# Kernel optimization log

Hardware: AMD Instinct MI355X
Metric: run time of the kernel (lower is better)

Reference implementation:

```python
import jax
import jax.numpy as jnp
from jax import lax
import numpy as np

D_MODEL = 2048
BATCH = 4
SEQ = 4096
DEPTH = 2

GRID_W = 64
CTX_LEN = 256
MIX_WIDTH = D_MODEL

RET_WIDTH = D_MODEL // 4
RET_HEAD_DIM = 128
RET_HEADS = RET_WIDTH // RET_HEAD_DIM
RET_CHUNK = 128
RET_GN_EPS = 1e-5

MLA_WIDTH = D_MODEL // 2
MLA_V = 128
MLA_HEADS = MLA_WIDTH // MLA_V
MLA_NOPE = 128
MLA_ROPE = 64
Q_LORA = D_MODEL // 4
KV_LORA = D_MODEL // 8
ATTN_BLOCK = 128
ROPE_BASE = 10000.0
MLA_SCALE = (MLA_NOPE + MLA_ROPE) ** -0.5

RWKV_WIDTH = D_MODEL // 4
RWKV_HEAD = 64
RWKV_HEADS = RWKV_WIDTH // RWKV_HEAD
RWKV_LORA = 64
RWKV_FEAT = 3 * RWKV_WIDTH + 4 * RWKV_LORA
RWKV_GN_EPS = 64e-5

IN_WIDTHS = (RET_WIDTH, RET_WIDTH, RET_WIDTH, RET_WIDTH,
             Q_LORA, KV_LORA, MLA_ROPE, MLA_WIDTH,
             RWKV_FEAT, RWKV_WIDTH)
N_IN = sum(IN_WIDTHS)

ALPHA = (2 * DEPTH) ** 0.25
OUT_INIT = (8 * DEPTH) ** -0.25
LN_EPS = 1e-5
RMS_EPS = 1e-6
F32 = jnp.float32


def split_cols(p, widths):
    out, start = [], 0
    for w in widths:
        out.append(p[..., start:start + w])
        start += w
    return out


def layer_norm(x, g, b, eps=LN_EPS):
    xf = x.astype(F32)
    mu = jnp.mean(xf, -1, keepdims=True)
    var = jnp.mean(jnp.square(xf - mu), -1, keepdims=True)
    return ((xf - mu) * lax.rsqrt(var + eps)).astype(x.dtype) * g + b


def rms_norm(x, g, eps=RMS_EPS):
    xf = x.astype(F32)
    return (xf * lax.rsqrt(jnp.mean(jnp.square(xf), -1, keepdims=True) + eps)).astype(x.dtype) * g


def head_group_norm(y, g, n_heads, eps):
    shp = y.shape
    yh = y.reshape(shp[:-1] + (n_heads, shp[-1] // n_heads)).astype(F32)
    mu = jnp.mean(yh, -1, keepdims=True)
    var = jnp.mean(jnp.square(yh - mu), -1, keepdims=True)
    return ((yh - mu) * lax.rsqrt(var + eps)).reshape(shp).astype(y.dtype) * g


def axial_rope(x, row, col):
    nf = MLA_ROPE // 4
    inv = ROPE_BASE ** (-jnp.arange(nf, dtype=F32) / nf)
    extra = (1,) * (x.ndim - 3)

    def rot(xh, pos):
        ang = pos.astype(F32)[:, None] * inv[None, :]
        ang = ang.reshape((ang.shape[0],) + extra + (nf,))
        cos, sin = jnp.cos(ang).astype(x.dtype), jnp.sin(ang).astype(x.dtype)
        x1, x2 = xh[..., :nf], xh[..., nf:]
        return jnp.concatenate([x1 * cos - x2 * sin, x2 * cos + x1 * sin], -1)

    half = MLA_ROPE // 2
    return jnp.concatenate([rot(x[..., :half], row), rot(x[..., half:], col)], -1)


def bidir_concat(a_ctx, a_lat):
    fwd = jnp.concatenate([a_ctx, a_lat], axis=1)
    bwd = jnp.concatenate([jnp.flip(a_ctx, 1), jnp.flip(a_lat, 1)], axis=1)
    return jnp.stack([fwd, bwd], 0)


def bidir_merge(y, n_ctx):
    y_ctx = y[0, :, :n_ctx] + jnp.flip(y[1, :, :n_ctx], 1)
    y_lat = y[0, :, n_ctx:] + jnp.flip(y[1, :, n_ctx:], 1)
    return y_ctx, y_lat


def centred_shift(p, mu):
    prev = jnp.pad(p[:, :-1], ((0, 0), (1, 0), (0, 0)))
    nxt = jnp.pad(p[:, 1:], ((0, 0), (0, 1), (0, 0)))
    return p + mu[0] * (prev - p) + mu[1] * (nxt - p)


def retention_bidir(q, k, v, decay_logit):
    out_dtype = q.dtype
    q, k, v = (t.astype(F32) for t in (q, k, v))
    n_dir, bsz, length, n_h, dh = q.shape
    C = RET_CHUNK
    nc = length // C
    k = k * dh ** -0.5
    q, k, v = (t.reshape(n_dir, bsz, nc, C, n_h, dh) for t in (q, k, v))
    log_g = jax.nn.log_sigmoid(decay_logit.astype(F32))
    i = jnp.arange(C, dtype=F32)
    rel = i[:, None] - i[None, :]
    dmask = jnp.where(rel >= 0, jnp.exp(jnp.maximum(rel, 0.0)[None, None] * log_g[:, :, None, None]), 0.0)
    s = jnp.einsum('dbnihe,dbnjhe->dbnhij', q, k) * dmask[:, None, None]
    intra = jnp.einsum('dbnhij,dbnjhe->dbnihe', s, v)
    zeta = jnp.exp((C - 1 - i)[None, :] * log_g[:, :, None])
    xi = jnp.exp((i + 1)[None, :] * log_g[:, :, None])
    u = jnp.einsum('dbnjhk,dhj,dbnjhv->ndbhkv', k, zeta, v)
    g_chunk = jnp.exp(C * log_g)[:, None, :, None, None]

    def step(state, u_n):
        return state * g_chunk + u_n, state

    _, s_prev = lax.scan(step, jnp.zeros(u.shape[1:], F32), u)
    cross = jnp.einsum('dbnihk,dhi,ndbhkv->dbnihv', q, xi, s_prev)
    return (intra + cross).reshape(n_dir, bsz, length, n_h * dh).astype(out_dtype)


def mla_attend(q_nope, q_rope, k_nope, k_rope, v):
    s = jnp.einsum('bqhd,bkhd->bhqk', q_nope, k_nope) + jnp.einsum('bqhr,bkr->bhqk', q_rope, k_rope)
    p = jax.nn.softmax(s.astype(F32) * MLA_SCALE, axis=-1).astype(v.dtype)
    return jnp.einsum('bhqk,bkhd->bqhd', p, v)


def rwkv7_bidir(r, k, v, w_lora, a_lora, w0, w2, a0, a2, k_k, k_a):
    out_dtype = r.dtype
    r, k, v, w_lora, a_lora = (t.astype(F32) for t in (r, k, v, w_lora, a_lora))
    n_dir, bsz, length, width = r.shape
    w_in_d = jnp.stack([w_lora[0, ..., :RWKV_LORA], w_lora[1, ..., RWKV_LORA:]])
    a_in_d = jnp.stack([a_lora[0, ..., :RWKV_LORA], a_lora[1, ..., RWKV_LORA:]])
    w_log = -jax.nn.softplus(-(w0[:, None, None] + jnp.einsum('dblr,drc->dblc', jnp.tanh(w_in_d), w2))) - 0.5
    decay = jnp.exp(-jnp.exp(w_log))
    a_rate = jax.nn.sigmoid(a0[:, None, None] + jnp.einsum('dblr,drc->dblc', a_in_d, a2))
    heads = lambda t: t.reshape(n_dir, bsz, length, RWKV_HEADS, RWKV_HEAD)
    kk = heads(k * k_k)
    kk = kk / jnp.maximum(jnp.sqrt(jnp.sum(jnp.square(kk), -1, keepdims=True)), 1e-12)
    k_eff = k * (1.0 + (a_rate - 1.0) * k_a)
    xs = tuple(jnp.moveaxis(t, 2, 0) for t in
               (heads(r), heads(decay), heads(k_eff), heads(v), -kk, kk * heads(a_rate)))

    def step(state, inp):
        r_t, w_t, k_t, v_t, a_t, b_t = inp
        sa = jnp.einsum('dbhvk,dbhk->dbhv', state, a_t)
        state = state * w_t[..., None, :] + sa[..., :, None] * b_t[..., None, :] + v_t[..., :, None] * k_t[..., None, :]
        return state, jnp.einsum('dbhvk,dbhk->dbhv', state, r_t)

    state0 = jnp.zeros((n_dir, bsz, RWKV_HEADS, RWKV_HEAD, RWKV_HEAD), F32)
    _, y = lax.scan(step, state0, xs)
    return jnp.moveaxis(y, 0, 2).reshape(n_dir, bsz, length, width).astype(out_dtype)


def mix_layer(x_lat, x_ctx, c, c_ctx, row, col, need_ctx, w_ada, b_ada, w_in, ret_decay_logit, ret_gn_g,
              mla_q_norm_g, mla_w_uq, mla_kv_norm_g, mla_w_ukv, rwkv_shift_mu, rwkv_w0, rwkv_w2, rwkv_a0,
              rwkv_a2, rwkv_k_k, rwkv_k_a, rwkv_r_k, rwkv_gn_g, w_out, ln_g, ln_b):
    bsz, n_lat = x_lat.shape[:2]
    n_ctx = x_ctx.shape[1]
    shift, scale, gate = jnp.split(jax.nn.silu(c) @ w_ada + b_ada, 3, axis=-1)
    shift_c, scale_c, gate_c = jnp.split(jax.nn.silu(c_ctx) @ w_ada + b_ada, 3, axis=-1)
    h_lat = x_lat * (1.0 + scale[:, None]) + shift[:, None]
    h_ctx = x_ctx * (1.0 + scale_c) + shift_c
    p_lat = split_cols(h_lat @ w_in, IN_WIDTHS)
    p_ctx = split_cols(h_ctx @ w_in, IN_WIDTHS)

    ret_seq = [bidir_concat(p_ctx[j], p_lat[j]).reshape(2, bsz, n_ctx + n_lat, RET_HEADS, RET_HEAD_DIM)
               for j in range(3)]
    ret_c, ret_l = bidir_merge(retention_bidir(ret_seq[0], ret_seq[1], ret_seq[2], ret_decay_logit), n_ctx)

    def ret_out(y, g):
        return head_group_norm(y, ret_gn_g, RET_HEADS, RET_GN_EPS) * jax.nn.silu(g)

    def q_heads(cq):
        q = (rms_norm(cq, mla_q_norm_g) @ mla_w_uq).reshape(cq.shape[:2] + (MLA_HEADS, MLA_NOPE + MLA_ROPE))
        return q[..., :MLA_NOPE], q[..., MLA_NOPE:]

    def kv_heads(ckv):
        kv = (rms_norm(ckv, mla_kv_norm_g) @ mla_w_ukv).reshape(ckv.shape[:2] + (MLA_HEADS, MLA_NOPE + MLA_V))
        return kv[..., :MLA_NOPE], kv[..., MLA_NOPE:]

    kn_c, v_c = kv_heads(p_ctx[5])
    kr_c = p_ctx[6]
    kn_l, v_l = kv_heads(p_lat[5])
    kr_l = axial_rope(p_lat[6], row, col)
    kn_all = jnp.concatenate([kn_c, kn_l], 1)
    kr_all = jnp.concatenate([kr_c, kr_l], 1)
    v_all = jnp.concatenate([v_c, v_l], 1)
    qn_l, qr_l = q_heads(p_lat[4])
    qr_l = axial_rope(qr_l, row, col)
    n_blk = n_lat // ATTN_BLOCK

    def to_blocks(t):
        return jnp.moveaxis(t.reshape((bsz, n_blk, ATTN_BLOCK) + t.shape[2:]), 1, 0)

    mla_l = lax.map(lambda qb: mla_attend(qb[0], qb[1], kn_all, kr_all, v_all), (to_blocks(qn_l), to_blocks(qr_l)))
    mla_l = jnp.moveaxis(mla_l, 0, 1).reshape(bsz, n_lat, MLA_WIDTH)

    feat_c = centred_shift(p_ctx[8], rwkv_shift_mu)
    feat_l = centred_shift(p_lat[8], rwkv_shift_mu)
    rw_seq = split_cols(bidir_concat(feat_c, feat_l), (RWKV_WIDTH,) * 3 + (2 * RWKV_LORA,) * 2)
    rw_c, rw_l = bidir_merge(rwkv7_bidir(rw_seq[0], rw_seq[1], rw_seq[2], rw_seq[3], rw_seq[4], rwkv_w0, rwkv_w2,
                                         rwkv_a0, rwkv_a2, rwkv_k_k, rwkv_k_a), n_ctx)

    def rwkv_out(y, feat, g):
        r_, k_, v_ = split_cols(feat, (RWKV_WIDTH,) * 3)
        shp = r_.shape[:-1] + (RWKV_HEADS, RWKV_HEAD)
        bonus = jnp.sum((r_ * k_).reshape(shp) * rwkv_r_k, -1, keepdims=True) * v_.reshape(shp)
        return (head_group_norm(y, rwkv_gn_g, RWKV_HEADS, RWKV_GN_EPS) + bonus.reshape(r_.shape)) * jax.nn.silu(g)

    def merge(ret_y, mla_y, rw_y, p, feat):
        return jnp.concatenate([ret_out(ret_y, p[3]), mla_y * jax.nn.silu(p[7]), rwkv_out(rw_y, feat, p[9])], -1) @ w_out

    x_lat_new = layer_norm(ALPHA * x_lat + gate[:, None] * merge(ret_l, mla_l, rw_l, p_lat, feat_l), ln_g, ln_b)
    if not need_ctx:
        return x_lat_new, x_ctx
    qn_c, qr_c = q_heads(p_ctx[4])
    mla_c = mla_attend(qn_c, qr_c, kn_c, kr_c, v_c).reshape(bsz, n_ctx, MLA_WIDTH)
    x_ctx_new = layer_norm(ALPHA * x_ctx + gate_c * merge(ret_c, mla_c, rw_c, p_ctx, feat_c), ln_g, ln_b)
# ... rest of the reference not shown
```

## Files before the change

### kernel.hip

```cpp
#include <hip/hip_runtime.h>
#include <hip/hip_cooperative_groups.h>
#include <cstdio>
namespace cg = cooperative_groups;

#define DI __device__ __forceinline__
typedef unsigned short u16;
using bf16x8 = __attribute__((ext_vector_type(8))) short;
using s16x4 = __attribute__((ext_vector_type(4))) short;
using f32x16 = __attribute__((ext_vector_type(16))) float;
using f32x4 = __attribute__((ext_vector_type(4))) float;
using u32x4 = __attribute__((ext_vector_type(4))) unsigned;
using u32x2 = __attribute__((ext_vector_type(2))) unsigned;
using f32x2 = __attribute__((ext_vector_type(2))) float;
#define MFMA(a, b, c) __builtin_amdgcn_mfma_f32_32x32x16_bf16((a), (b), (c), 0, 0, 0)

constexpr int DM = 2048, NIN = 6208, NLAT = 16384, NTOK = 17408, LPOS = 4352;
constexpr int NTHR = 512;
constexpr size_t LDS_BYTES = 143360;
constexpr float ALPHA = 1.4142135623730951f;
constexpr float QSCALE = 0.07216878364870323f * 1.4426950408889634f;

struct KP {
  const float *x, *c, *ctx, *c_ctx, *w_ada, *b_ada, *w_in, *ret_logit, *ret_gn, *q_g, *w_uq, *kv_g, *w_ukv, *mu, *w0, *w2, *a0,
      *a2, *k_k, *k_a, *r_k, *rw_gn, *w_out, *ln_g, *ln_b;
  float* out;
  u16 *P, *H, *Q, *Kn, *Vt, *Kr, *Yret, *Yrw, *WinT, *WuqT, *WukvT, *WoutT, *W2T, *A2T;
  float *X1c, *mod;
  unsigned* cnt;
};

DI int otid() { int t = threadIdx.x; asm volatile("" : "+v"(t)); return t; }
DI int obid() { int t = blockIdx.x; asm volatile("" : "+s"(t)); return t; }
template <int CTRL> DI float dppf(float v) {
  return __builtin_bit_cast(float, __builtin_amdgcn_update_dpp(0, __builtin_bit_cast(int, v), CTRL, 0xf, 0xf, true));
}
DI float sum8(float x) { x += dppf<0xB1>(x); x += dppf<0x4E>(x); x += dppf<0x141>(x); return x; }
DI float sum16(float x) { x += dppf<0xB1>(x); x += dppf<0x4E>(x); x += dppf<0x141>(x); x += dppf<0x140>(x); return x; }
DI float bf2f(u16 v) { return __uint_as_float(((unsigned)v) << 16); }
DI float bflo(unsigned v) { return __uint_as_float(v << 16); }
DI float bfhi(unsigned v) { return __uint_as_float(v & 0xffff0000u); }
DI u16 f2bf(float a) { __bf16 r = (__bf16)a; return __builtin_bit_cast(u16, r); }
DI unsigned pk2(float a, float b) {
  typedef __bf16 bf2 __attribute__((ext_vector_type(2)));
  typedef float f2 __attribute__((ext_vector_type(2)));
  f2 v = {a, b};
  bf2 r = __builtin_convertvector(v, bf2);
  return __builtin_bit_cast(unsigned, r);
}
DI int crow(int reg, int h) { return (reg & 3) + 8 * (reg >> 2) + 4 * h; }
DI float silu(float x) { return x / (1.f + __expf(-x)); }
DI void unpack8(const bf16x8& v, float* f) {
  u32x4 u = __builtin_bit_cast(u32x4, v);
#pragma unroll
  for (int i = 0; i < 4; ++i) { f[2 * i] = bflo(u[i]); f[2 * i + 1] = bfhi(u[i]); }
}
DI bf16x8 pack8(const float* f) {
  u32x4 u;
#pragma unroll
  for (int i = 0; i < 4; ++i) u[i] = pk2(f[2 * i], f[2 * i + 1]);
  return __builtin_bit_cast(bf16x8, u);
}
DI bf16x8 ld8(const u16* p) { return *(const bf16x8*)p; }
DI bf16x8 zero8() { bf16x8 z = {0, 0, 0, 0, 0, 0, 0, 0}; return z; }
DI f32x16 zero16() { f32x16 z; for (int i = 0; i < 16; ++i) z[i] = 0.f; return z; }
DI s16x4 trread(const u16* p) {
  return __builtin_amdgcn_ds_read_tr16_b64_v4i16((s16x4 __attribute__((address_space(3)))*)(p));
}
DI bf16x8 cat4(s16x4 lo, s16x4 hi) { return __builtin_shufflevector(lo, hi, 0, 1, 2, 3, 4, 5, 6, 7); }
DI void rope_cs(int pos, int i, float& cs, float& sn) {
  float inv = exp2f(-(float)i * (13.287712379549449f / 16.f));
  float rev = (float)pos * inv * 0.15915494309189535f;
  rev -= floorf(rev);
  cs = __builtin_amdgcn_cosf(rev);
  sn = __builtin_amdgcn_sinf(rev);
}

DI void transpose_item(const float* src, u16* dst, int K, int N, int kt, int nt, char* smem) {
  float* tile = (float*)smem;
  const int tid = otid();
  __syncthreads();
  {
    const int kk = tid >> 4, n4 = tid & 15;
#pragma unroll
    for (int i = 0; i < 2; ++i) {
      const int k = kk + 32 * i;
      f32x4 v = *(const f32x4*)(src + (size_t)(kt * 64 + k) * N + nt * 64 + n4 * 4);
      tile[k * 65 + n4 * 4 + 0] = v[0]; tile[k * 65 + n4 * 4 + 1] = v[1];
      tile[k * 65 + n4 * 4 + 2] = v[2]; tile[k * 65 + n4 * 4 + 3] = v[3];
    }
  }
  __syncthreads();
  {
    const int n = tid >> 3, k8 = tid & 7;
    float f[8];
#pragma unroll
    for (int j = 0; j < 8; ++j) f[j] = tile[(k8 * 8 + j) * 65 + n];
    *(bf16x8*)(dst + (size_t)(nt * 64 + n) * K + kt * 64 + k8 * 8) = pack8(f);
  }
}

DI void convert_weights(const KP& p, int layer, char* smem) {
  const int n_in = 32 * 97, n_uq = 8 * 24, n_ukv = 4 * 32, n_out = 32 * 32, n_lora = 8;
  const int total = n_in + n_uq + n_ukv + n_out + 4 * n_lora;
  for (int it = obid(); it < total; it += gridDim.x) {
    int i = it;
    if (i < n_in) { transpose_item(p.w_in + (size_t)layer * DM * NIN, p.WinT, DM, NIN, i / 97, i % 97, smem); continue; }
    i -= n_in;
    if (i < n_uq) { transpose_item(p.w_uq + (size_t)layer * 512 * 1536, p.WuqT, 512, 1536, i / 24, i % 24, smem); continue; }
    i -= n_uq;
    if (i < n_ukv) { transpose_item(p.w_ukv + (size_t)layer * 256 * 2048, p.WukvT, 256, 2048, i / 32, i % 32, smem); continue; }
    i -= n_ukv;
    if (i < n_out) { transpose_item(p.w_out + (size_t)layer * DM * DM, p.WoutT, DM, DM, i / 32, i % 32, smem); continue; }
    i -= n_out;
    {
      const int which = i / (2 * n_lora), r = i % (2 * n_lora), d = r / n_lora, nt = r % n_lora;
      const float* src = (which ? p.a2 : p.w2) + ((size_t)layer * 2 + d) * 64 * 512;
      u16* dst = (which ? p.A2T : p.W2T) + (size_t)d * 512 * 64;
      transpose_item(src, dst, 64, 512, 0, nt, smem);
    }
  }
}

DI void mod_phase(const KP& p, char* smem) {
  float* sc = (float*)smem;
  float* red = sc + 5 * 2048;
  const int tid = otid();
  __syncthreads();
  for (int i = tid; i < 5 * 2048; i += NTHR) {
    float v = i < 4 * 2048 ? p.c[i] : p.c_ctx[i - 4 * 2048];
    sc[i] = silu(v);
  }
  __syncthreads();
  const int kg = tid >> 5, col = tid & 31;
  for (int it = obid(); it < 384; it += gridDim.x) {
    const int layer = it / 192, j = (it % 192) * 32 + col;
    const float* w = p.w_ada + (size_t)layer * DM * 6144 + j;
    float acc[5] = {0.f, 0.f, 0.f, 0.f, 0.f};
    for (int k = kg * 128; k < kg * 128 + 128; ++k) {
      float wv = w[(size_t)k * 6144];
#pragma unroll
      for (int r = 0; r < 5; ++r) acc[r] += sc[r * 2048 + k] * wv;
    }
#pragma unroll
    for (int r = 0; r < 5; ++r) red[(kg * 5 + r) * 32 + col] = acc[r];
    __syncthreads();
    if (tid < 160) {
      const int r = tid >> 5;
      float s = p.b_ada[(size_t)layer * 6144 + j];
      for (int g = 0; g < 16; ++g) s += red[(g * 5 + r) * 32 + col];
      p.mod[((size_t)layer * 5 + r) * 6144 + j] = s;
    }
    __syncthreads();
  }
}

DI void h0_phase(const KP& p) {
  const int lane = otid() & 63, w = otid() >> 6;
  for (int row = obid() * 8 + w; row < NTOK; row += gridDim.x * 8) {
    const float* src = row < NLAT ? p.x + (size_t)row * DM : p.ctx + (size_t)(row - NLAT) * DM;
    const int bb = row < NLAT ? (row >> 12) : 4;
    const float* md = p.mod + (size_t)bb * 6144;
#pragma unroll
    for (int i = 0; i < 8; ++i) {
      const int c = (i * 64 + lane) * 4;
      f32x4 v = *(const f32x4*)(src + c), sh = *(const f32x4*)(md + c), scl = *(const f32x4*)(md + 2048 + c);
      u32x2 o;
      o[0] = pk2(v[0] * (1.f + scl[0]) + sh[0], v[1] * (1.f + scl[1]) + sh[1]);
      o[1] = pk2(v[2] * (1.f + scl[2]) + sh[2], v[3] * (1.f + scl[3]) + sh[3]);
      *(u32x2*)(p.H + (size_t)row * DM + c) = o;
    }
  }
}

DI void gemm_tile(const KP& p, int mode, int layer, int m0, int n0, char* smem) {
  u16* As = (u16*)smem;
  u16* Bs = As + 256 * 72;
  float* rs = (float*)(Bs + 128 * 72);
  const int tid = otid(), lane = tid & 63, w = tid >> 6, wm = w >> 1, wn = w & 1, l31 = lane & 31, h = lane >> 5;
  const u16* A; const u16* Bt; const float* gv = nullptr; int lda, K, N;
  if (mode == 0) { A = p.H; lda = DM; K = DM; N = NIN; Bt = p.WinT; }
  else if (mode == 1) { A = p.P + 2048; lda = NIN; K = 512; N = 1536; Bt = p.WuqT; gv = p.q_g + layer * 512; }
  else if (mode == 2) { A = p.P + 2560; lda = NIN; K = 256; N = 2048; Bt = p.WukvT; gv = p.kv_g + layer * 256; }
  else { A = p.H; lda = DM; K = DM; N = DM; Bt = p.WoutT; }
  const bool xf = (mode == 1 || mode == 2);
  __syncthreads();
  if (xf) {
    const int r = tid >> 1, part = tid & 1;
    const u16* src = A + (size_t)(m0 + r) * lda + part * (K >> 1);
    float ss = 0.f;
    for (int i = 0; i < (K >> 1); i += 8) {
      float f[8]; unpack8(ld8(src + i), f);
#pragma unroll
      for (int j = 0; j < 8; ++j) ss += f[j] * f[j];
    }
    ss += __shfl_xor(ss, 1);
    if (!part) rs[r] = rsqrtf(ss / (float)K + 1e-6f);
    __syncthreads();
  }
  f32x16 acc[2][2];
#pragma unroll
  for (int i = 0; i < 2; ++i)
#pragma unroll
    for (int j = 0; j < 2; ++j) acc[i][j] = zero16();
  bf16x8 ra[4], rb[2];
  const int arow = tid >> 3, ac = tid & 7;
  auto loadg = [&](int k0) {
#pragma unroll
    for (int i = 0; i < 4; ++i) {
      const int row = arow + 64 * i;
      bf16x8 v = ld8(A + (size_t)(m0 + row) * lda + k0 + ac * 8);
      if (xf) {
        float f[8]; unpack8(v, f);
        const float s = rs[row];
        f32x4 g0 = *(const f32x4*)(gv + k0 + ac * 8), g1 = *(const f32x4*)(gv + k0 + ac * 8 + 4);
#pragma unroll
        for (int j = 0; j < 4; ++j) { f[j] *= s * g0[j]; f[4 + j] *= s * g1[j]; }
        v = pack8(f);
      }
      ra[i] = v;
    }
#pragma unroll
    for (int i = 0; i < 2; ++i) {
      int nrow = n0 + arow + 64 * i;
      nrow = nrow < N ? nrow : N - 1;
      rb[i] = ld8(Bt + (size_t)nrow * K + k0 + ac * 8);
    }
  };
  loadg(0);
  for (int k0 = 0; k0 < K; k0 += 64) {
    __syncthreads();
#pragma unroll
    for (int i = 0; i < 4; ++i) *(bf16x8*)(As + (arow + 64 * i) * 72 + ac * 8) = ra[i];
#pragma unroll
    for (int i = 0; i < 2; ++i) *(bf16x8*)(Bs + (arow + 64 * i) * 72 + ac * 8) = rb[i];
    __syncthreads();
    if (k0 + 64 < K) loadg(k0 + 64);
#pragma unroll
    for (int ks = 0; ks < 4; ++ks) {
      bf16x8 a0 = ld8(As + (wm * 64 + l31) * 72 + ks * 16 + h * 8);
      bf16x8 a1 = ld8(As + (wm * 64 + 32 + l31) * 72 + ks * 16 + h * 8);
      bf16x8 b0 = ld8(Bs + (wn * 64 + l31) * 72 + ks * 16 + h * 8);
      bf16x8 b1 = ld8(Bs + (wn * 64 + 32 + l31) * 72 + ks * 16 + h * 8);
      acc[0][0] = MFMA(a0, b0, acc[0][0]);
      acc[0][1] = MFMA(a0, b1, acc[0][1]);
      acc[1][0] = MFMA(a1, b0, acc[1][0]);
      acc[1][1] = MFMA(a1, b1, acc[1][1]);
    }
  }
#pragma unroll
  for (int mi = 0; mi < 2; ++mi)
#pragma unroll
    for (int ni = 0; ni < 2; ++ni) {
      const int cb = n0 + wn * 64 + ni * 32;
      if (cb >= N) continue;
      const int col = cb + l31;
      const int rb0 = m0 + wm * 64 + mi * 32;
      const f32x16& a = acc[mi][ni];
      if (mode == 0) {
#pragma unroll
        for (int r = 0; r < 16; ++r) p.P[(size_t)(rb0 + crow(r, h)) * NIN + col] = f2bf(a[r]);
      } else if (mode == 1) {
        const int dd = cb % 192;
        const bool rope = (dd >= 128) && (rb0 < NLAT);
        const int part = (dd - 128) >> 5;
#pragma unroll
        for (int r = 0; r < 16; ++r) {
          const int row = rb0 + crow(r, h);
          float v = a[r] * QSCALE;
          if (rope) {
            const int t = row & 4095;
            const int pos = part ? (t & 63) : (t >> 6);
            float cs, sn; rope_cs(pos, l31 & 15, cs, sn);
            const float pr = __shfl_xor(v, 16);
            v = (l31 < 16) ? (v * cs - pr * sn) : (v * cs + pr * sn);
          }
          p.Q[(size_t)row * 1536 + col] = f2bf(v);
        }
      } else if (mode == 2) {
        const int head = col >> 8, dd = col & 255;
#pragma unroll
        for (int g = 0; g < 4; ++g) {
          const int row = rb0 + 8 * g + 4 * h;
          int b, pos;
          if (row < NLAT) { b = row >> 12; pos = 256 + (row & 4095); } else { b = (row - NLAT) >> 8; pos = (row - NLAT) & 255; }
          if (dd < 128) {
#pragma unroll
            for (int j = 0; j < 4; ++j) p.Kn[((size_t)(b * 8 + head) * LPOS + pos + j) * 128 + dd] = f2bf(a[4 * g + j]);
          } else {
            u32x2 o; o[0] = pk2(a[4 * g], a[4 * g + 1]); o[1] = pk2(a[4 * g + 2], a[4 * g + 3]);
            *(u32x2*)(p.Vt + ((size_t)(b * 8 + head) * 128 + (dd - 128)) * LPOS + pos) = o;
          }
        }
      } else {
#pragma unroll
        for (int r = 0; r < 16; ++r) {
          const int row = rb0 + crow(r, h);
          const int bb = row < NLAT ? (row >> 12) : 4;
          const float gate = p.mod[((size_t)layer * 5 + bb) * 6144 + 4096 + col];
          float xv;
          float* dst;
          if (row < NLAT) {
            dst = p.out + (size_t)row * DM + col;
            xv = layer == 0 ? p.x[(size_t)row * DM + col] : *dst;
          } else {
            dst = p.X1c + (size_t)(row - NLAT) * DM + col;
            xv = p.ctx[(size_t)(row - NLAT) * DM + col];
          }
          *dst = ALPHA * xv + gate * a[r];
        }
      }
    }
}

DI void krope_item(const KP& p, int it) {
  const int tid = otid(), tok = tid >> 6, dim = tid & 63;
  const int row = it * 8 + tok;
  const u16* src = p.P + (size_t)row * NIN + 2816;
  float v = bf2f(src[dim]);
  int b, pos;
  if (row < NLAT) {
    const float pr = bf2f(src[dim ^ 16]);
    const int t = row & 4095, part = dim >> 5;
    const int ps = part ? (t & 63) : (t >> 6);
    float cs, sn; rope_cs(ps, dim & 15, cs, sn);
    v = ((dim & 31) < 16) ? (v * cs - pr * sn) : (v * cs + pr * sn);
    b = row >> 12; pos = 256 + t;
  } else { b = (row - NLAT) >> 8; pos = (row - NLAT) & 255; }
  p.Kr[((size_t)b * LPOS + pos) * 64 + dim] = f2bf(v);
}

DI void attn_item(const KP& p, int qrow0, int b, int hd, int nkeys, char* smem) {
  constexpr int STG = 64 * 200 + 128 * 72;
  u16* base = (u16*)smem;
  const int tid = otid(), lane = tid & 63, w = tid >> 6, l31 = lane & 31, h = lane >> 5;
  const int qrow = qrow0 + 32 * w + l31;
  bf16x8 qf[12];
  {
    const u16* qp = p.Q + (size_t)qrow * 1536 + hd * 192 + 8 * h;
#pragma unroll
    for (int ks = 0; ks < 12; ++ks) qf[ks] = ld8(qp + 16 * ks);
  }
  f32x16 o[4];
#pragma unroll
  for (int i = 0; i < 4; ++i) o[i] = zero16();
  float m = -1e30f, lsum = 0.f;
  const u16* kn = p.Kn + (size_t)(b * 8 + hd) * LPOS * 128;
  const u16* kr = p.Kr + (size_t)b * LPOS * 64;
  const u16* vt = p.Vt + (size_t)(b * 8 + hd) * 128 * LPOS;
  int kkey[3], kc[3];
#pragma unroll
  for (int i = 0; i < 3; ++i) { const int idx = tid + NTHR * i; kkey[i] = idx / 24; kc[i] = idx % 24; }
  bf16x8 rk[3], rv[2];
  auto loadg = [&](int kt0) {
#pragma unroll
    for (int i = 0; i < 3; ++i) {
      const u16* src = kc[i] < 16 ? kn + (size_t)(kt0 + kkey[i]) * 128 + kc[i] * 8 : kr + (size_t)(kt0 + kkey[i]) * 64 + (kc[i] - 16) * 8;
      rk[i] = ld8(src);
    }
#pragma unroll
    for (int i = 0; i < 2; ++i) {
      const int idx = tid + NTHR * i, dd = idx >> 3, c = idx & 7;
      rv[i] = ld8(vt + (size_t)dd * LPOS + kt0 + c * 8);
    }
  };
  auto stage = [&](int buf) {
    u16* Ksm = base + buf * STG;
    u16* Vsm = Ksm + 64 * 200;
#pragma unroll
    for (int i = 0; i < 3; ++i) *(bf16x8*)(Ksm + kkey[i] * 200 + kc[i] * 8) = rk[i];
#pragma unroll
    for (int i = 0; i < 2; ++i) {
      const int idx = tid + NTHR * i, dd = idx >> 3, c = idx & 7;
      u32x4 u = __builtin_bit_cast(u32x4, rv[i]);
      u32x2 lo = {u[0], u[1]}, hi = {u[2], u[3]};
      u16* dst = Vsm + dd * 72 + 16 * (c >> 1) + 4 * (c & 1);
      *(u32x2*)dst = lo;
      *(u32x2*)(dst + 8) = hi;
    }
  };
  __syncthreads();
  loadg(0);
  stage(0);
  __syncthreads();
  const int ntile = nkeys >> 6;
  for (int t = 0; t < ntile; ++t) {
    const u16* Ksm = base + (t & 1) * STG;
    const u16* Vsm = Ksm + 64 * 200;
    if (t + 1 < ntile) loadg((t + 1) * 64);
    f32x16 s[2];
#pragma unroll
    for (int kt = 0; kt < 2; ++kt) {
      s[kt] = zero16();
#pragma unroll
      for (int ks = 0; ks < 12; ++ks) {
        bf16x8 a = ld8(Ksm + (kt * 32 + l31) * 200 + ks * 16 + h * 8);
        s[kt] = MFMA(a, qf[ks], s[kt]);
        if ((ks & 3) == 3) asm volatile("" ::: "memory");
      }
    }
    float mx = s[0][0];
#pragma unroll
    for (int r = 0; r < 16; ++r) { mx = fmaxf(mx, s[0][r]); mx = fmaxf(mx, s[1][r]); }
    mx = fmaxf(mx, __shfl_xor(mx, 32));
    const float mnew = fmaxf(m, mx);
    const float alpha = __builtin_amdgcn_exp2f(m - mnew);
    m = mnew;
    float ps = 0.f;
#pragma unroll
    for (int kt = 0; kt < 2; ++kt)
// ... 324 lines not shown
            float sa1 = (S1[0] * R[3][0] + S1[1] * R[3][1]) + (S1[2] * R[3][2] + S1[3] * R[3][3]);
            sa0 = sum16(sa0); sa1 = sum16(sa1);
            float y0 = 0.f, y1 = 0.f;
#pragma unroll
            for (int k = 0; k < 4; ++k) {
              S0[k] = S0[k] * R[1][k] + (sa0 * R[4][k] + vv[0] * R[2][k]);
              S1[k] = S1[k] * R[1][k] + (sa1 * R[4][k] + vv[1] * R[2][k]);
              y0 += S0[k] * R[0][k]; y1 += S1[k] * R[0][k];
            }
            y0 = sum16(y0); y1 = sum16(y1);
            if (kq == 0) *(unsigned*)(yp + (size_t)i * 512) = pk2(y0, y1);
          };
          ldstep(s0, A, va);
          for (int s = s0; s < s1; s += 2) {
            ldstep(s + 1, Bq, vb);
            step(A, va, s);
            if (s + 2 < s1) ldstep(s + 2, A, va);
            step(Bq, vb, s + 1);
          }
        }
        __syncthreads();
      }
    }
  }
}

DI void merge_phase(const KP& p, int layer, int M) {
  const int lane = otid() & 63, w = otid() >> 6;
  const float* mu0 = p.mu + (size_t)layer * 2 * 1792;
  const float* mu1 = mu0 + 1792;
  for (int row = obid() * 8 + w; row < M; row += gridDim.x * 8) {
    const int ch0 = lane * 8;
    {
      float y0[8], y1[8], y[8];
      unpack8(ld8(p.Yret + (size_t)row * 512 + ch0), y0);
      unpack8(ld8(p.Yret + ((size_t)NTOK + row) * 512 + ch0), y1);
      float s = 0.f;
#pragma unroll
      for (int j = 0; j < 8; ++j) { y[j] = y0[j] + y1[j]; s += y[j]; }
      s += __shfl_xor(s, 1); s += __shfl_xor(s, 2); s += __shfl_xor(s, 4); s += __shfl_xor(s, 8);
      const float mean = s * (1.f / 128.f);
      float v = 0.f;
#pragma unroll
      for (int j = 0; j < 8; ++j) { const float dlt = y[j] - mean; v += dlt * dlt; }
      v += __shfl_xor(v, 1); v += __shfl_xor(v, 2); v += __shfl_xor(v, 4); v += __shfl_xor(v, 8);
      const float rstd = rsqrtf(v * (1.f / 128.f) + 1e-5f);
      float gt[8], o[8];
      unpack8(ld8(p.P + (size_t)row * NIN + 1536 + ch0), gt);
#pragma unroll
      for (int j = 0; j < 8; ++j) o[j] = (y[j] - mean) * rstd * p.ret_gn[layer * 512 + ch0 + j] * silu(gt[j]);
      *(bf16x8*)(p.H + (size_t)row * DM + ch0) = pack8(o);
    }
    {
      float y0[8], y1[8], y[8];
      unpack8(ld8(p.Yrw + (size_t)row * 512 + ch0), y0);
      unpack8(ld8(p.Yrw + ((size_t)NTOK + row) * 512 + ch0), y1);
      float s = 0.f;
#pragma unroll
      for (int j = 0; j < 8; ++j) { y[j] = y0[j] + y1[j]; s += y[j]; }
      s += __shfl_xor(s, 1); s += __shfl_xor(s, 2); s += __shfl_xor(s, 4);
      const float mean = s * (1.f / 64.f);
      float v = 0.f;
#pragma unroll
      for (int j = 0; j < 8; ++j) { const float dlt = y[j] - mean; v += dlt * dlt; }
      v += __shfl_xor(v, 1); v += __shfl_xor(v, 2); v += __shfl_xor(v, 4);
      const float rstd = rsqrtf(v * (1.f / 64.f) + 64e-5f);
      int o, len;
      if (row < NLAT) { o = row & 4095; len = 4096; } else { o = (row - NLAT) & 255; len = 256; }
      float f[3][8];
#pragma unroll
      for (int g = 0; g < 3; ++g) {
        const int col = 3904 + 512 * g + ch0;
        const u16* src = p.P + (size_t)row * NIN + col;
        float cur[8], prv[8], nxt[8];
        unpack8(ld8(src), cur);
        if (o > 0) unpack8(ld8(src - NIN), prv); else { for (int j = 0; j < 8; ++j) prv[j] = 0.f; }
        if (o < len - 1) unpack8(ld8(src + NIN), nxt); else { for (int j = 0; j < 8; ++j) nxt[j] = 0.f; }
#pragma unroll
        for (int j = 0; j < 8; ++j) {
          const float m0v = mu0[col - 3904 + j], m1v = mu1[col - 3904 + j];
          f[g][j] = cur[j] + m0v * (prv[j] - cur[j]) + m1v * (nxt[j] - cur[j]);
        }
      }
      float rk = 0.f;
#pragma unroll
      for (int j = 0; j < 8; ++j) rk += f[0][j] * f[1][j] * p.r_k[layer * 512 + ch0 + j];
      rk += __shfl_xor(rk, 1); rk += __shfl_xor(rk, 2); rk += __shfl_xor(rk, 4);
      float gt[8], ov[8];
      unpack8(ld8(p.P + (size_t)row * NIN + 5696 + ch0), gt);
#pragma unroll
      for (int j = 0; j < 8; ++j)
        ov[j] = ((y[j] - mean) * rstd * p.rw_gn[layer * 512 + ch0 + j] + rk * f[2][j]) * silu(gt[j]);
      *(bf16x8*)(p.H + (size_t)row * DM + 1536 + ch0) = pack8(ov);
    }
  }
}

DI void ln_phase(const KP& p, int layer, int M) {
  const int lane = otid() & 63, w = otid() >> 6;
  const float* g = p.ln_g + layer * DM;
  const float* bb_ = p.ln_b + layer * DM;
  for (int row = obid() * 8 + w; row < M; row += gridDim.x * 8) {
    float* ptr = row < NLAT ? p.out + (size_t)row * DM : p.X1c + (size_t)(row - NLAT) * DM;
    f32x4 v[8];
    float s = 0.f;
#pragma unroll
    for (int i = 0; i < 8; ++i) { v[i] = *(const f32x4*)(ptr + (i * 64 + lane) * 4); s += v[i][0] + v[i][1] + v[i][2] + v[i][3]; }
#pragma unroll
    for (int o = 1; o < 64; o <<= 1) s += __shfl_xor(s, o);
    const float mean = s * (1.f / 2048.f);
    float q = 0.f;
#pragma unroll
    for (int i = 0; i < 8; ++i)
#pragma unroll
      for (int j = 0; j < 4; ++j) { const float dlt = v[i][j] - mean; q += dlt * dlt; }
#pragma unroll
    for (int o = 1; o < 64; o <<= 1) q += __shfl_xor(q, o);
    const float rstd = rsqrtf(q * (1.f / 2048.f) + 1e-5f);
    const int bidx = row < NLAT ? (row >> 12) : 4;
    const float* md = p.mod + ((size_t)5 + bidx) * 6144;
#pragma unroll
    for (int i = 0; i < 8; ++i) {
      const int c = (i * 64 + lane) * 4;
      f32x4 gg = *(const f32x4*)(g + c), bbv = *(const f32x4*)(bb_ + c), y;
#pragma unroll
      for (int j = 0; j < 4; ++j) y[j] = (v[i][j] - mean) * rstd * gg[j] + bbv[j];
      *(f32x4*)(ptr + c) = y;
      if (layer == 0) {
        f32x4 sh = *(const f32x4*)(md + c), scl = *(const f32x4*)(md + 2048 + c);
        u32x2 o;
        o[0] = pk2(y[0] * (1.f + scl[0]) + sh[0], y[1] * (1.f + scl[1]) + sh[1]);
        o[1] = pk2(y[2] * (1.f + scl[2]) + sh[2], y[3] * (1.f + scl[3]) + sh[3]);
        *(u32x2*)(p.H + (size_t)row * DM + c) = o;
      }
    }
  }
}

__global__ void __launch_bounds__(NTHR) hybrid_block_megakernel(KP p) {
  extern __shared__ __attribute__((aligned(16))) char smem[];
  cg::grid_group grid = cg::this_grid();
  __shared__ int s_item;
  const int tid = otid();

  if (obid() == 0 && tid < 8) p.cnt[tid] = 0u;
  mod_phase(p, smem);
  convert_weights(p, 0, smem);
  grid.sync();
  h0_phase(p);
  grid.sync();

  for (int layer = 0; layer < 2; ++layer) {
    const int Mq = layer == 0 ? NTOK : NLAT;
    for (int it = obid(); it < 68 * 49; it += gridDim.x) {
      const int nt = it / 68, mt = it % 68;
      gemm_tile(p, 0, layer, mt * 256, nt * 128, smem);
    }
    grid.sync();
    {
      const int n_uq = (Mq / 256) * 12, n_ukv = 68 * 16, n_kr = NTOK / 8;
      for (int it = obid(); it < n_uq + n_ukv + n_kr; it += gridDim.x) {
        if (it < n_uq) gemm_tile(p, 1, layer, (it / 12) * 256, (it % 12) * 128, smem);
        else if (it < n_uq + n_ukv) { const int i = it - n_uq; gemm_tile(p, 2, layer, (i / 16) * 256, (i % 16) * 128, smem); }
        else krope_item(p, it - n_uq - n_ukv);
      }
    }
    grid.sync();
    {
      for (int ch = obid(); ch < 160; ch += gridDim.x) {
        if (ch < 128) rwkv_chain(p, layer, ch, smem); else ret_chain(p, layer, ch - 128, smem);
      }
      const int n_att = layer == 0 ? 512 + 32 : 512;
      while (true) {
        __syncthreads();
        if (tid == 0) s_item = (int)atomicAdd(&p.cnt[layer], 1u);
        __syncthreads();
        const int it = s_item;
        if (it >= n_att) break;
        if (it < 512) {
          const int b = it >> 7, hd = (it >> 4) & 7, qb = it & 15;
          attn_item(p, b * 4096 + qb * 256, b, hd, LPOS, smem);
        } else {
          const int i = it - 512, b = i >> 3, hd = i & 7;
          attn_item(p, NLAT + b * 256, b, hd, 256, smem);
        }
      }
    }
    grid.sync();
    merge_phase(p, layer, Mq);
    grid.sync();
    for (int it = obid(); it < (Mq / 256) * 16; it += gridDim.x) {
      const int nt = it % 16, mt = it / 16;
      gemm_tile(p, 3, layer, mt * 256, nt * 128, smem);
    }
    grid.sync();
    ln_phase(p, layer, Mq);
    if (layer == 0) {
      convert_weights(p, 1, smem);
      grid.sync();
    }
  }
}

extern "C" void kernel_launch(void* const* d_in, const int* in_sizes, int n_in, void* d_out, int out_size, void* d_ws,
                              size_t ws_size, hipStream_t stream) {
  static int grid_blocks = 0;
  if (!grid_blocks) {
    int dev = 0, cus = 0, per_cu = 0;
    hipGetDevice(&dev);
    hipDeviceGetAttribute(&cus, hipDeviceAttributeMultiprocessorCount, dev);
    hipFuncSetAttribute((const void*)hybrid_block_megakernel, hipFuncAttributeMaxDynamicSharedMemorySize, (int)LDS_BYTES);
    hipOccupancyMaxActiveBlocksPerMultiprocessor(&per_cu, hybrid_block_megakernel, NTHR, LDS_BYTES);
    if (per_cu > 1) per_cu = 1;
    grid_blocks = cus * per_cu;
  }
  KP p{};
  const float* const* in = (const float* const*)d_in;
  p.x = in[0]; p.c = in[1]; p.ctx = in[2]; p.c_ctx = in[3]; p.w_ada = in[4]; p.b_ada = in[5]; p.w_in = in[6];
  p.ret_logit = in[7]; p.ret_gn = in[8]; p.q_g = in[9]; p.w_uq = in[10]; p.kv_g = in[11]; p.w_ukv = in[12]; p.mu = in[13];
  p.w0 = in[14]; p.w2 = in[15]; p.a0 = in[16]; p.a2 = in[17]; p.k_k = in[18]; p.k_a = in[19]; p.r_k = in[20]; p.rw_gn = in[21];
  p.w_out = in[22]; p.ln_g = in[23]; p.ln_b = in[24];
  p.out = (float*)d_out;
  char* ws = (char*)d_ws;
  size_t off = 0;
  auto take = [&](size_t bytes) { char* r = ws + off; off += (bytes + 255) & ~(size_t)255; return r; };
  p.P = (u16*)take((size_t)NTOK * NIN * 2);
  p.H = (u16*)take((size_t)NTOK * DM * 2);
  p.Q = (u16*)take((size_t)NTOK * 1536 * 2);
  p.Kn = (u16*)take((size_t)4 * 8 * LPOS * 128 * 2);
  p.Vt = (u16*)take((size_t)4 * 8 * 128 * LPOS * 2);
  p.Kr = (u16*)take((size_t)4 * LPOS * 64 * 2);
  p.Yret = (u16*)take((size_t)2 * NTOK * 512 * 2);
  p.Yrw = (u16*)take((size_t)2 * NTOK * 512 * 2);
  p.WinT = (u16*)take((size_t)NIN * DM * 2);
  p.WuqT = (u16*)take((size_t)1536 * 512 * 2);
  p.WukvT = (u16*)take((size_t)2048 * 256 * 2);
  p.WoutT = (u16*)take((size_t)DM * DM * 2);
  p.W2T = (u16*)take((size_t)2 * 512 * 64 * 2);
  p.A2T = (u16*)take((size_t)2 * 512 * 64 * 2);
  p.X1c = (float*)take((size_t)1024 * DM * 4);
  p.mod = (float*)take((size_t)2 * 5 * 6144 * 4);
  p.cnt = (unsigned*)take(256);
  if (off > ws_size) { fprintf(stderr, "workspace too small: need %zu have %zu\n", off, ws_size); return; }
  void* args[] = {&p};
  hipError_t e = hipLaunchCooperativeKernel((void*)hybrid_block_megakernel, dim3(grid_blocks), dim3(NTHR), args, LDS_BYTES, stream);
  if (e != hipSuccess) fprintf(stderr, "cooperative launch failed: %s (grid %d)\n", hipGetErrorString(e), grid_blocks);
}
```

Measured before the change: 5.633 ms.

## Widen GEMM tiles to 256x256 with double-buffered LDS staging

The GEMM tile grows from 256x128 to 256x256, with each wave now computing a 128x64 sub-tile over a 2x4 wave grid. The LDS is split into two stages so global loads for the next K step overlap the MFMA work on the current one, which removes one barrier per iteration. Tile counts in all four GEMM phases are halved to match. The aim is more operand reuse per LDS read and better latency hiding, in exchange for more accumulator registers, more LDS, and fewer tiles to balance across the grid; waves whose columns fall past N skip their MFMAs.

```diff
diff --git a/kernel.hip b/kernel.hip
--- a/kernel.hip
+++ b/kernel.hip
@@ -16,7 +16,7 @@
 
 constexpr int DM = 2048, NIN = 6208, NLAT = 16384, NTOK = 17408, LPOS = 4352;
 constexpr int NTHR = 512;
-constexpr size_t LDS_BYTES = 143360;
+constexpr size_t LDS_BYTES = 149504;
 constexpr float ALPHA = 1.4142135623730951f;
 constexpr float QSCALE = 0.07216878364870323f * 1.4426950408889634f;
 
@@ -173,16 +173,17 @@
 }
 
 DI void gemm_tile(const KP& p, int mode, int layer, int m0, int n0, char* smem) {
-  u16* As = (u16*)smem;
-  u16* Bs = As + 256 * 72;
-  float* rs = (float*)(Bs + 128 * 72);
-  const int tid = otid(), lane = tid & 63, w = tid >> 6, wm = w >> 1, wn = w & 1, l31 = lane & 31, h = lane >> 5;
+  constexpr int STG = 512 * 72;
+  u16* base = (u16*)smem;
+  float* rs = (float*)(base + 2 * STG);
+  const int tid = otid(), lane = tid & 63, w = tid >> 6, wm = w >> 2, wn = w & 3, l31 = lane & 31, h = lane >> 5;
   const u16* A; const u16* Bt; const float* gv = nullptr; int lda, K, N;
   if (mode == 0) { A = p.H; lda = DM; K = DM; N = NIN; Bt = p.WinT; }
   else if (mode == 1) { A = p.P + 2048; lda = NIN; K = 512; N = 1536; Bt = p.WuqT; gv = p.q_g + layer * 512; }
   else if (mode == 2) { A = p.P + 2560; lda = NIN; K = 256; N = 2048; Bt = p.WukvT; gv = p.kv_g + layer * 256; }
   else { A = p.H; lda = DM; K = DM; N = DM; Bt = p.WoutT; }
   const bool xf = (mode == 1 || mode == 2);
+  const bool active = (n0 + wn * 64) < N;
   __syncthreads();
   if (xf) {
     const int r = tid >> 1, part = tid & 1;
@@ -197,12 +198,12 @@
     if (!part) rs[r] = rsqrtf(ss / (float)K + 1e-6f);
     __syncthreads();
   }
-  f32x16 acc[2][2];
-#pragma unroll
-  for (int i = 0; i < 2; ++i)
+  f32x16 acc[4][2];
+#pragma unroll
+  for (int i = 0; i < 4; ++i)
 #pragma unroll
     for (int j = 0; j < 2; ++j) acc[i][j] = zero16();
-  bf16x8 ra[4], rb[2];
+  bf16x8 ra[4], rb[4];
   const int arow = tid >> 3, ac = tid & 7;
   auto loadg = [&](int k0) {
 #pragma unroll
@@ -211,50 +212,62 @@
       bf16x8 v = ld8(A + (size_t)(m0 + row) * lda + k0 + ac * 8);
       if (xf) {
         float f[8]; unpack8(v, f);
-        const float s = rs[row];
+        const float sc = rs[row];
         f32x4 g0 = *(const f32x4*)(gv + k0 + ac * 8), g1 = *(const f32x4*)(gv + k0 + ac * 8 + 4);
 #pragma unroll
-        for (int j = 0; j < 4; ++j) { f[j] *= s * g0[j]; f[4 + j] *= s * g1[j]; }
+        for (int j = 0; j < 4; ++j) { f[j] *= sc * g0[j]; f[4 + j] *= sc * g1[j]; }
         v = pack8(f);
       }
       ra[i] = v;
     }
 #pragma unroll
-    for (int i = 0; i < 2; ++i) {
+    for (int i = 0; i < 4; ++i) {
       int nrow = n0 + arow + 64 * i;
       nrow = nrow < N ? nrow : N - 1;
       rb[i] = ld8(Bt + (size_t)nrow * K + k0 + ac * 8);
     }
   };
+  auto stage = [&](int buf) {
+    u16* As = base + buf * STG;
+    u16* Bs = As + 256 * 72;
+#pragma unroll
+    for (int i = 0; i < 4; ++i) *(bf16x8*)(As + (arow + 64 * i) * 72 + ac * 8) = ra[i];
+#pragma unroll
+    for (int i = 0; i < 4; ++i) *(bf16x8*)(Bs + (arow + 64 * i) * 72 + ac * 8) = rb[i];
+  };
   loadg(0);
-  for (int k0 = 0; k0 < K; k0 += 64) {
+  stage(0);
+  __syncthreads();
+  const int nk = K >> 6;
+  for (int kt = 0; kt < nk; ++kt) {
+    const u16* As = base + (kt & 1) * STG;
+    const u16* Bs = As + 256 * 72;
+    if (kt + 1 < nk) loadg((kt + 1) * 64);
+    if (active) {
+#pragma unroll
+      for (int ks = 0; ks < 4; ++ks) {
+        bf16x8 bfr[2], afr[4];
+#pragma unroll
+        for (int ni = 0; ni < 2; ++ni) bfr[ni] = ld8(Bs + (wn * 64 + ni * 32 + l31) * 72 + ks * 16 + h * 8);
+#pragma unroll
+        for (int mi = 0; mi < 4; ++mi) afr[mi] = ld8(As + (wm * 128 + mi * 32 + l31) * 72 + ks * 16 + h * 8);
+#pragma unroll
+        for (int mi = 0; mi < 4; ++mi)
+#pragma unroll
+          for (int ni = 0; ni < 2; ++ni) acc[mi][ni] = MFMA(afr[mi], bfr[ni], acc[mi][ni]);
+      }
+    }
+    if (kt + 1 < nk) stage((kt + 1) & 1);
     __syncthreads();
-#pragma unroll
-    for (int i = 0; i < 4; ++i) *(bf16x8*)(As + (arow + 64 * i) * 72 + ac * 8) = ra[i];
-#pragma unroll
-    for (int i = 0; i < 2; ++i) *(bf16x8*)(Bs + (arow + 64 * i) * 72 + ac * 8) = rb[i];
-    __syncthreads();
-    if (k0 + 64 < K) loadg(k0 + 64);
-#pragma unroll
-    for (int ks = 0; ks < 4; ++ks) {
-      bf16x8 a0 = ld8(As + (wm * 64 + l31) * 72 + ks * 16 + h * 8);
-      bf16x8 a1 = ld8(As + (wm * 64 + 32 + l31) * 72 + ks * 16 + h * 8);
-      bf16x8 b0 = ld8(Bs + (wn * 64 + l31) * 72 + ks * 16 + h * 8);
-      bf16x8 b1 = ld8(Bs + (wn * 64 + 32 + l31) * 72 + ks * 16 + h * 8);
-      acc[0][0] = MFMA(a0, b0, acc[0][0]);
-      acc[0][1] = MFMA(a0, b1, acc[0][1]);
-      acc[1][0] = MFMA(a1, b0, acc[1][0]);
-      acc[1][1] = MFMA(a1, b1, acc[1][1]);
-    }
-  }
-#pragma unroll
-  for (int mi = 0; mi < 2; ++mi)
+  }
+#pragma unroll
+  for (int mi = 0; mi < 4; ++mi)
 #pragma unroll
     for (int ni = 0; ni < 2; ++ni) {
       const int cb = n0 + wn * 64 + ni * 32;
       if (cb >= N) continue;
       const int col = cb + l31;
-      const int rb0 = m0 + wm * 64 + mi * 32;
+      const int rb0 = m0 + wm * 128 + mi * 32;
       const f32x16& a = acc[mi][ni];
       if (mode == 0) {
 #pragma unroll
@@ -885,16 +898,16 @@
 
   for (int layer = 0; layer < 2; ++layer) {
     const int Mq = layer == 0 ? NTOK : NLAT;
-    for (int it = obid(); it < 68 * 49; it += gridDim.x) {
+    for (int it = obid(); it < 68 * 25; it += gridDim.x) {
       const int nt = it / 68, mt = it % 68;
-      gemm_tile(p, 0, layer, mt * 256, nt * 128, smem);
+      gemm_tile(p, 0, layer, mt * 256, nt * 256, smem);
     }
     grid.sync();
     {
-      const int n_uq = (Mq / 256) * 12, n_ukv = 68 * 16, n_kr = NTOK / 8;
+      const int n_uq = (Mq / 256) * 6, n_ukv = 68 * 8, n_kr = NTOK / 8;
       for (int it = obid(); it < n_uq + n_ukv + n_kr; it += gridDim.x) {
-        if (it < n_uq) gemm_tile(p, 1, layer, (it / 12) * 256, (it % 12) * 128, smem);
-        else if (it < n_uq + n_ukv) { const int i = it - n_uq; gemm_tile(p, 2, layer, (i / 16) * 256, (i % 16) * 128, smem); }
+        if (it < n_uq) gemm_tile(p, 1, layer, (it / 6) * 256, (it % 6) * 256, smem);
+        else if (it < n_uq + n_ukv) { const int i = it - n_uq; gemm_tile(p, 2, layer, (i / 8) * 256, (i % 8) * 256, smem); }
         else krope_item(p, it - n_uq - n_ukv);
       }
     }
@@ -922,9 +935,9 @@
     grid.sync();
     merge_phase(p, layer, Mq);
     grid.sync();
-    for (int it = obid(); it < (Mq / 256) * 16; it += gridDim.x) {
-      const int nt = it % 16, mt = it / 16;
-      gemm_tile(p, 3, layer, mt * 256, nt * 128, smem);
+    for (int it = obid(); it < (Mq / 256) * 8; it += gridDim.x) {
+      const int nt = it % 8, mt = it / 8;
+      gemm_tile(p, 3, layer, mt * 256, nt * 256, smem);
     }
     grid.sync();
     ln_phase(p, layer, Mq);
```

New measurement: 5.255 ms. 6.7% less time.
